# Optimization experiments

Measured on AMD Instinct MI355X. Metric: run time of the kernel, lower is better.

## Reference

```python
import math
import jax, jax.numpy as jnp
from jax import lax

D_MODEL = 1024
BATCH = 4
SEQ = 8192
DEPTH = 2

N_EVEN = (DEPTH + 1) // 2
N_ODD = DEPTH // 2
EPS = 1e-6

SSD_D_INNER = D_MODEL
SSD_HEAD_DIM = 64
SSD_N_HEADS = SSD_D_INNER // SSD_HEAD_DIM
SSD_N_GROUPS = 2
SSD_D_STATE = 128
SSD_CONV = 4
SSD_CHUNK = 128
SSD_CONV_DIM = SSD_D_INNER + 2 * SSD_N_GROUPS * SSD_D_STATE

S5_WIDTH = D_MODEL
S5_GROUP = 16
S5_N_GROUPS = S5_WIDTH // S5_GROUP
S5_STATE = 64

HYB_IN = SSD_D_INNER + SSD_CONV_DIM + SSD_N_HEADS + S5_WIDTH
HYB_OUT = SSD_D_INNER + S5_WIDTH

ATT_HEAD_DIM = 128
ATT_KV_HEADS = D_MODEL // ATT_HEAD_DIM
ATT_PATTERNS = ((128, 1), (512, 4), (2048, 16))
ATT_N_PAT = len(ATT_PATTERNS)
ATT_Q_HEADS = ATT_N_PAT * ATT_KV_HEADS
ATT_BLOCK = 128
ATT_QKV = (ATT_Q_HEADS + 2 * ATT_KV_HEADS) * ATT_HEAD_DIM
ATT_OUT = ATT_KV_HEADS * ATT_HEAD_DIM

FFN_HIDDEN = -((-8 * D_MODEL) // (3 * 256)) * 256


def rms_norm(x, g):
    x32 = x.astype(jnp.float32)
    y = x32 * lax.rsqrt(jnp.mean(x32 * x32, axis=-1, keepdims=True) + EPS)
    return (y * g.astype(jnp.float32)).astype(x.dtype)


def causal_dwconv(x, w, b):
    y = lax.conv_general_dilated(
        x, w[:, None, :].astype(x.dtype), window_strides=(1,),
        padding=[(w.shape[0] - 1, 0)], dimension_numbers=('NWC', 'WIO', 'NWC'),
        feature_group_count=x.shape[-1])
    return y + b.astype(x.dtype)


def ssd_scan(x, a, b, c):
    bs, l, h, p = x.shape
    g, n = b.shape[2], b.shape[3]
    r = h // g
    t = SSD_CHUNK
    nc = l // t
    xc = x.reshape(bs, nc, t, g, r, p)
    ac = jnp.cumsum(a.reshape(bs, nc, t, g, r), axis=2)
    bc = b.reshape(bs, nc, t, g, n)
    cc = c.reshape(bs, nc, t, g, n)
    causal = jnp.tril(jnp.ones((t, t), bool))[:, :, None, None]
    decay = jnp.exp(jnp.where(causal, ac[:, :, :, None] - ac[:, :, None, :], -jnp.inf))
    cb = jnp.einsum('bclgn,bcsgn->bclsg', cc, bc)
    y_diag = jnp.einsum('bclsg,bclsgr,bcsgrp->bclgrp', cb, decay, xc)
    decay_to_end = jnp.exp(ac[:, :, -1:] - ac)
    states = jnp.einsum('bcsgn,bcsgr,bcsgrp->bcgrpn', bc, decay_to_end, xc)
    chunk_decay = jnp.exp(ac[:, :, -1])

    def step(h_prev, inp):
        dec, st = inp
        return dec[..., None, None] * h_prev + st, h_prev

    h0 = jnp.zeros((bs, g, r, p, n), x.dtype)
    _, prev = lax.scan(step, h0, (jnp.moveaxis(chunk_decay, 1, 0), jnp.moveaxis(states, 1, 0)))
    prev = jnp.moveaxis(prev, 0, 1)
    y_off = jnp.einsum('bclgn,bcgrpn,bclgr->bclgrp', cc, prev, jnp.exp(ac))
    return (y_diag + y_off).reshape(bs, l, h, p)


def ssd_mixer(z, xbc, dt_raw, conv_w, conv_b, dt_bias, a_log, d_skip, norm_g):
    f32 = jnp.float32
    bs, l, _ = z.shape
    gn = SSD_N_GROUPS * SSD_D_STATE
    xbc = jax.nn.silu(causal_dwconv(xbc, conv_w, conv_b)).astype(f32)
    xs = xbc[..., :SSD_D_INNER].reshape(bs, l, SSD_N_HEADS, SSD_HEAD_DIM)
    bm = xbc[..., SSD_D_INNER:SSD_D_INNER + gn].reshape(bs, l, SSD_N_GROUPS, SSD_D_STATE)
    cm = xbc[..., SSD_D_INNER + gn:].reshape(bs, l, SSD_N_GROUPS, SSD_D_STATE)
    dt = jax.nn.softplus(dt_raw.astype(f32) + dt_bias.astype(f32))
    a = -jnp.exp(a_log.astype(f32))
    y = ssd_scan(xs * dt[..., None], dt * a, bm, cm) + d_skip.astype(f32)[:, None] * xs
    y = y.reshape(bs, l, SSD_D_INNER) * jax.nn.silu(z.astype(f32))
    yg = y.reshape(bs, l, SSD_N_GROUPS, SSD_D_INNER // SSD_N_GROUPS)
    yg = yg * lax.rsqrt(jnp.mean(yg * yg, axis=-1, keepdims=True) + EPS)
    return (yg.reshape(bs, l, SSD_D_INNER) * norm_g.astype(f32)).astype(z.dtype)


def complex_linear_combine(e1, e2):
    a1r, a1i, b1r, b1i = e1
    a2r, a2i, b2r, b2i = e2
    return (a2r * a1r - a2i * a1i, a2r * a1i + a2i * a1r,
            a2r * b1r - a2i * b1i + b2r, a2r * b1i + a2i * b1r + b2i)


def s5_mixer(u, lam_re, lam_im, log_dt, b_re, b_im, c_re, c_im, d_skip, glu_w, glu_b):
    f32 = jnp.float32
    bs, l, _ = u.shape
    lam_re, lam_im = lam_re.astype(f32), lam_im.astype(f32)
    dt = jnp.exp(log_dt.astype(f32))[:, None]
    mag = jnp.exp(lam_re * dt)
    a_re, a_im = mag * jnp.cos(lam_im * dt), mag * jnp.sin(lam_im * dt)
    den = lam_re * lam_re + lam_im * lam_im
    q_re = ((a_re - 1.0) * lam_re + a_im * lam_im) / den
    q_im = (a_im * lam_re - (a_re - 1.0) * lam_im) / den
    b_re, b_im = b_re.astype(f32), b_im.astype(f32)
    bb_re = q_re[..., None] * b_re - q_im[..., None] * b_im
    bb_im = q_re[..., None] * b_im + q_im[..., None] * b_re
    c_re, c_im = c_re.astype(f32), c_im.astype(f32)
    u_g = u.astype(f32).reshape(bs, l, S5_N_GROUPS, S5_GROUP)

    def run_sequence(us):
        bu_re = jnp.einsum('lgc,gpc->lgp', us, bb_re)
        bu_im = jnp.einsum('lgc,gpc->lgp', us, bb_im)
        ar = jnp.broadcast_to(a_re, bu_re.shape)
        ai = jnp.broadcast_to(a_im, bu_re.shape)
        _, _, h_re, h_im = lax.associative_scan(complex_linear_combine, (ar, ai, bu_re, bu_im), axis=0)
        return jnp.einsum('lgp,gcp->lgc', h_re, c_re) - jnp.einsum('lgp,gcp->lgc', h_im, c_im)

    y = lax.map(run_sequence, u_g)
    y = y + d_skip.astype(f32).reshape(S5_N_GROUPS, S5_GROUP) * u_g
    y = jax.nn.gelu(y.reshape(bs, l, S5_WIDTH), approximate=False)
    y = y * jax.nn.sigmoid(y @ glu_w.astype(f32) + glu_b.astype(f32))
    return y.astype(u.dtype)


def dilated_window_attention(q, k, v, window, dilation):
    bs, l, h, e = q.shape
    span = window // dilation
    unit = dilation * ATT_BLOCK
    lp = -(-l // unit) * unit
    m = lp // dilation
    nb = m // ATT_BLOCK

    def to_blocks(t):
        t = jnp.pad(t, ((0, 0), (0, lp - l), (0, 0), (0, 0))).reshape(bs, m, dilation, h, e)
        return jnp.swapaxes(t, 1, 2).reshape(bs, dilation, nb, ATT_BLOCK, h, e)

    def with_prev(t):
        prev = jnp.pad(t, ((0, 0), (0, 0), (1, 0), (0, 0), (0, 0), (0, 0)))[:, :, :-1]
        return jnp.concatenate([prev, t], axis=3)

    qb = to_blocks(q)
    kb = with_prev(to_blocks(k))
    vb = with_prev(to_blocks(v))
    s = jnp.einsum('brnqhe,brnkhe->brnhqk', qb, kb).astype(jnp.float32) * (e ** -0.5)
    qi = jnp.arange(ATT_BLOCK)[:, None]
    kj = jnp.arange(2 * ATT_BLOCK)[None, :]
    dist = ATT_BLOCK + qi - kj
    band = (dist >= 0) & (dist <= span)
    has_prev = jnp.arange(nb)[:, None, None] > 0
    valid = band[None] & (has_prev | (kj >= ATT_BLOCK)[None])
    s = jnp.where(valid[:, None], s, -jnp.inf)
    s_max = jnp.max(s, axis=-1, keepdims=True)
    p = jnp.exp(s - s_max)
    den = jnp.sum(p, axis=-1, keepdims=True)
    o = jnp.einsum('brnhqk,brnkhe->brnqhe', p / den, vb.astype(jnp.float32))
    lse = (s_max + jnp.log(den))[..., 0]
    o = jnp.swapaxes(o.reshape(bs, dilation, m, h, e), 1, 2).reshape(bs, lp, h, e)[:, :l]
    lse = jnp.swapaxes(jnp.swapaxes(lse, 3, 4).reshape(bs, dilation, m, h), 1, 2).reshape(bs, lp, h)[:, :l]
    return o, lse


def dilated_attention_mixer(h, w_qkv, w_o):
    bs, l, _ = h.shape
    nq = ATT_Q_HEADS * ATT_HEAD_DIM
    nk = ATT_KV_HEADS * ATT_HEAD_DIM
    qkv = h @ w_qkv
    q = qkv[..., :nq].reshape(bs, l, ATT_N_PAT, ATT_KV_HEADS, ATT_HEAD_DIM)
    k = qkv[..., nq:nq + nk].reshape(bs, l, ATT_KV_HEADS, ATT_HEAD_DIM)
    v = qkv[..., nq + nk:].reshape(bs, l, ATT_KV_HEADS, ATT_HEAD_DIM)
    outs, lses = [], []
    for i, (window, dilation) in enumerate(ATT_PATTERNS):
        o, lse = dilated_window_attention(q[:, :, i], k, v, window, dilation)
        outs.append(o)
        lses.append(lse)
    wts = jax.nn.softmax(jnp.stack(lses), axis=0)
    o = jnp.sum(wts[..., None] * jnp.stack(outs), axis=0)
    return o.reshape(bs, l, ATT_OUT).astype(h.dtype) @ w_o


def swiglu(h, w_in, w_out):
    g, u = jnp.split(h @ w_in, 2, axis=-1)
    return (jax.nn.silu(g) * u) @ w_out


def setup_inputs(seed: int = 0) -> dict:
    key = jax.random.key(seed)
    ks = jax.random.split(key, 32)
    f32 = jnp.float32

    def nrm(k, shape, scale):
        return jax.random.normal(k, shape, f32) * scale

    D = D_MODEL
    dt0 = jnp.exp(jax.random.uniform(ks[12], (N_EVEN, SSD_N_HEADS), f32, math.log(1e-3), math.log(1e-1)))
    lam_im = jnp.pi * jnp.arange(S5_STATE, dtype=f32)
    return {
        "x": nrm(ks[0], (BATCH, SEQ, D), 1.0),
        "c": nrm(ks[1], (BATCH, D), 1.0),
        "ada_w": nrm(ks[2], (DEPTH, D, 6 * D), 0.5 * D ** -0.5),
        "ada_b": nrm(ks[3], (DEPTH, 6 * D), 0.02),
        "mix_pre_g": 1.0 + nrm(ks[4], (DEPTH, D), 0.02),
        "mix_post_g": 1.0 + nrm(ks[5], (DEPTH, D), 0.02),
        "ffn_pre_g": 1.0 + nrm(ks[6], (DEPTH, D), 0.02),
        "ffn_post_g": 1.0 + nrm(ks[7], (DEPTH, D), 0.02),
        "ffn_w_in": nrm(ks[8], (DEPTH, D, 2 * FFN_HIDDEN), D ** -0.5),
        "ffn_w_out": nrm(ks[9], (DEPTH, FFN_HIDDEN, D), FFN_HIDDEN ** -0.5),
        "hyb_w_in": nrm(ks[10], (N_EVEN, D, HYB_IN), D ** -0.5),
        "ssd_conv_w": nrm(ks[11], (N_EVEN, SSD_CONV, SSD_CONV_DIM), SSD_CONV ** -0.5),
        "ssd_conv_b": nrm(ks[13], (N_EVEN, SSD_CONV_DIM), 0.02),
        "ssd_dt_bias": dt0 + jnp.log(-jnp.expm1(-dt0)),
        "ssd_a_log": jnp.log(jax.random.uniform(ks[14], (N_EVEN, SSD_N_HEADS), f32, 1.0, 16.0)),
        "ssd_d": 1.0 + nrm(ks[15], (N_EVEN, SSD_N_HEADS), 0.1),
        "ssd_norm_g": 1.0 + nrm(ks[16], (N_EVEN, SSD_D_INNER), 0.02),
        "s5_lambda_re": -0.5 + nrm(ks[17], (N_EVEN, S5_N_GROUPS, S5_STATE), 0.01),
        "s5_lambda_im": lam_im + nrm(ks[18], (N_EVEN, S5_N_GROUPS, S5_STATE), 0.01),
        "s5_log_dt": jax.random.uniform(ks[19], (N_EVEN, S5_N_GROUPS), f32, math.log(1e-3), math.log(1e-1)),
        "s5_b_re": nrm(ks[20], (N_EVEN, S5_N_GROUPS, S5_STATE, S5_GROUP), (2 * S5_GROUP) ** -0.5),
        "s5_b_im": nrm(ks[21], (N_EVEN, S5_N_GROUPS, S5_STATE, S5_GROUP), (2 * S5_GROUP) ** -0.5),
        "s5_c_re": nrm(ks[22], (N_EVEN, S5_N_GROUPS, S5_GROUP, S5_STATE), (2 * S5_STATE) ** -0.5),
# ... rest of the reference not shown
```

## Files before the change

kernel.hip:

```cpp
#include <hip/hip_runtime.h>
#include <hip/hip_cooperative_groups.h>
#include <cstdio>
#include <cstdint>
namespace cg = cooperative_groups;

#define LAS __attribute__((address_space(3)))
typedef unsigned short bf16;
typedef short bf16x8 __attribute__((ext_vector_type(8)));
typedef float f32x4 __attribute__((ext_vector_type(4)));
typedef unsigned u32x4 __attribute__((ext_vector_type(4)));
typedef unsigned u32x2 __attribute__((ext_vector_type(2)));

#ifndef N_LAUNCH_PER_PHASE
#define N_LAUNCH_PER_PHASE 0
#endif

constexpr int NTOK = 32768, DM = 1024, SEQ = 8192, NPH = 22;
constexpr float EPS = 1e-6f;
constexpr size_t MiB = 1u << 20;
constexpr size_t WS_MOD = 0;
constexpr size_t WS_A16 = 256 * 1024;
constexpr size_t WS_CD = 320 * 1024;
constexpr size_t WS_BAR = 512 * 1024;
constexpr size_t WS_LSE = 1 * MiB;
// ... 183 lines not shown
            else { const int j = col - 2560, gg = j >> 4, cp = j & 15, chunk = row >> 4, s = row & 15;
                   *(u32x4*)(ug + ((size_t)(gg * 2048 + chunk)) * 384 + s * 16 + cp) = pack8(v0, v1); }
        EPI_LOOP_END
    } };
struct EpiQKV { bf16* base;
    __device__ __forceinline__ void operator()(const f32x4 (&acc)[2][2][4][2], const Unit& u, int wr, int wc, int fr, int fq) const {
        EPI_LOOP_BEGIN
            const int sect = col >> 10, hh = (col >> 7) & 7, d = col & 127, b = row >> 13, t = row & 8191;
            *(u32x4*)(base + (((size_t)(sect * 4 + b) * 8 + hh) * 8192 + t) * 128 + d) = pack8(v0, v1);
        EPI_LOOP_END
    } };
struct EpiSwiglu { bf16* hid;
    __device__ __forceinline__ void operator()(const f32x4 (&acc)[2][2][4][2], const Unit& u, int wr, int wc, int fr, int fq) const {
#pragma unroll
        for (int ai = 0; ai < 2; ++ai)
#pragma unroll
            for (int m = 0; m < 4; ++m) { const int row = u.pm * BM + ai * HALF + wr * 64 + m * 16 + fr; const int col = u.pn * 128 + wc * 32 + 8 * fq;
                f32x4 r0, r1;
#pragma unroll
                for (int i = 0; i < 4; ++i) { r0[i] = siluf(acc[ai][0][m][0][i]) * acc[ai][1][m][0][i]; r1[i] = siluf(acc[ai][0][m][1][i]) * acc[ai][1][m][1][i]; }
                *(u32x4*)(hid + (size_t)row * 2816 + col) = pack8(r0, r1); }
    } };
struct EpiGlu { const bf16* y; const float* gb; bf16* ycat;
    __device__ __forceinline__ void operator()(const f32x4 (&acc)[2][2][4][2], const Unit& u, int wr, int wc, int fr, int fq) const {
        EPI_LOOP_BEGIN
            float yv[8]; unpack8(*(const u32x4*)(y + (size_t)row * 1024 + col), yv);
            const f32x4 b0 = *(const f32x4*)(gb + col), b1 = *(const f32x4*)(gb + col + 4); f32x4 r0, r1;
#pragma unroll
            for (int i = 0; i < 4; ++i) { r0[i] = yv[i] * sigmf(v0[i] + b0[i]); r1[i] = yv[4 + i] * sigmf(v1[i] + b1[i]); }
            *(u32x4*)(ycat + (size_t)row * 2048 + 1024 + col) = pack8(r0, r1);
            __builtin_amdgcn_sched_barrier(0);
        EPI_LOOP_END
    } };
struct EpiS5State { float* hloc;
    __device__ __forceinline__ void operator()(const f32x4 (&acc)[2][2][4][2], const Unit& u, int wr, int wc, int fr, int fq) const {
#pragma unroll
        for (int ai = 0; ai < 2; ++ai)
#pragma unroll
            for (int m = 0; m < 4; ++m) { const int row = u.pm * BM + ai * HALF + wr * 64 + m * 16 + fr; const int col = wc * 32 + 8 * fq;
                *(f32x4*)(hloc + (size_t)row * 128 + col) = acc[ai][0][m][0]; *(f32x4*)(hloc + (size_t)row * 128 + col + 4) = acc[ai][0][m][1]; }
    } };
struct EpiS5Y { const bf16* ug; const float* dsk; bf16* s5y;
    __device__ __forceinline__ void operator()(const f32x4 (&acc)[2][2][4][2], const Unit& u, int wr, int wc, int fr, int fq) const {
        EPI_LOOP_BEGIN
            const int gg = row >> 11, chunk = row & 2047, t = col >> 4, c0 = col & 15, tok = chunk * 16 + t, ch = gg * 16 + c0;
            f32x4 r0, r1;
#pragma unroll
            for (int i = 0; i < 4; ++i) { r0[i] = gelu_erf(v0[i]); r1[i] = gelu_erf(v1[i]); }
            *(u32x4*)(s5y + (size_t)tok * 1024 + ch) = pack8(r0, r1);
            __builtin_amdgcn_sched_barrier(0);
        EPI_LOOP_END
    } };
}

__device__ __forceinline__ void tr_item(const float* W, int N, int src_c0, bf16* WT, int K, int dst_r0, int k0, LAS float* scr, int lane) {
    f32x4 v[16];
    const int kr = lane >> 4, nc = (lane & 15) * 4;
#pragma unroll
    for (int i = 0; i < 16; ++i) v[i] = *(const f32x4*)(W + (size_t)(k0 + 4 * i + kr) * N + src_c0 + nc);
#pragma unroll
    for (int i = 0; i < 16; ++i) { LAS float* d = scr + (4 * i + kr) * 65 + nc; d[0] = v[i][0]; d[1] = v[i][1]; d[2] = v[i][2]; d[3] = v[i][3]; }
    LDS_WAIT(); __builtin_amdgcn_wave_barrier();
    const int c = lane & 7;
#pragma unroll
    for (int j = 0; j < 8; ++j) { const int n = (lane >> 3) + 8 * j; const LAS float* q = scr + (8 * c) * 65 + n;
        u32x4 o; o.x = pk2(q[0 * 65], q[1 * 65]); o.y = pk2(q[2 * 65], q[3 * 65]); o.z = pk2(q[4 * 65], q[5 * 65]); o.w = pk2(q[6 * 65], q[7 * 65]);
        *(u32x4*)(WT + (size_t)(dst_r0 + n) * K + k0 + 8 * c) = o; }
    LDS_WAIT(); __builtin_amdgcn_wave_barrier();
}

template <int MAP>
__device__ __forceinline__ void tr_matrix_item(const float* W, int N, bf16* WT, int K, int NR, int item, LAS float* scr, int lane) {
    const int nrb = NR / 64, kb = item / nrb, rb = item % nrb, r0 = rb * 64;
    int sc;
    if (MAP == 0) sc = r0;
    else if (MAP == 1) sc = r0 < 2560 ? r0 : r0 + 16;
    else { const int t = r0 >> 8, w = r0 & 255; sc = w < 128 ? 128 * t + w : 2816 + 128 * t + (w - 128); }
    tr_item(W, N, sc, WT, K, r0, kb * 64, scr, lane);
}

__device__ __forceinline__ void phase_prologue(const Params& P, LAS unsigned char* lds) {
    const int tid = threadIdx.x, lane = tid & 63, wave = __builtin_amdgcn_readfirstlane(tid >> 6);
    unsigned char* ws = P.ws;
    {
        const int g = blockIdx.x >> 2, q = blockIdx.x & 3;
        LAS float* pwr = (LAS float*)lds;
        LAS float* pwi = pwr + 17 * 64;
        LAS float* qq = pwi + 17 * 64;
        LAS float* bbr = qq + 128;
        LAS float* bbi = bbr + 1024;
        LAS float* ccr = bbi + 1024;
        LAS float* cci = ccr + 1024;
        LAS float* Kd = cci + 1024;
        LAS float* dsk = Kd + 4096;
        const float* lam_re = P.in[17]; const float* lam_im = P.in[18]; const float* log_dt = P.in[19];
        const float* b_re = P.in[20]; const float* b_im = P.in[21]; const float* c_re = P.in[22]; const float* c_im = P.in[23];
        if (tid < 16) dsk[tid] = P.in[24][g * 16 + tid];
        for (int e = tid; e < 17 * 64; e += 512) { const int p = e & 63, d = e >> 6; const float lre = lam_re[g * 64 + p], lim = lam_im[g * 64 + p], dt = expf(log_dt[g]);
            const float mag = expf(lre * dt * (float)d), ang = lim * dt * (float)d; pwr[d * 64 + p] = mag * cosf(ang); pwi[d * 64 + p] = mag * sinf(ang); }
        __syncthreads();
        if (tid < 64) {
            const int p = tid; const float lre = lam_re[g * 64 + p], lim = lam_im[g * 64 + p];
            const float are = pwr[64 + p], aim = pwi[64 + p], den = lre * lre + lim * lim;
            qq[2 * p] = ((are - 1.f) * lre + aim * lim) / den; qq[2 * p + 1] = (aim * lre - (are - 1.f) * lim) / den;
            if (q == 0) { float* a16 = (float*)(ws + WS_A16); a16[(g * 64 + p) * 2] = pwr[16 * 64 + p]; a16[(g * 64 + p) * 2 + 1] = pwi[16 * 64 + p]; }
        }
        __syncthreads();
        for (int e = tid; e < 1024; e += 512) { const int p = e >> 4, cp = e & 15; const float br = b_re[(g * 64 + p) * 16 + cp], bi = b_im[(g * 64 + p) * 16 + cp], qr = qq[2 * p], qi = qq[2 * p + 1];
            bbr[e] = qr * br - qi * bi; bbi[e] = qr * bi + qi * br;
            const int c = e >> 6, p2 = e & 63; ccr[e] = c_re[(g * 16 + c) * 64 + p2]; cci[e] = c_im[(g * 16 + c) * 64 + p2]; }
        __syncthreads();
        for (int e = tid; e < 1024; e += 512) { const int d = e >> 6, c = 4 * q + ((e >> 4) & 3), cp = e & 15; float s = 0.f;
            for (int p = 0; p < 64; ++p) { const float pr = pwr[d * 64 + p], pi = pwi[d * 64 + p], br = bbr[p * 16 + cp], bi = bbi[p * 16 + cp];
                const float tr = pr * br - pi * bi, ti = pr * bi + pi * br; s += ccr[c * 64 + p] * tr - cci[c * 64 + p] * ti; }
            Kd[(d * 16 + c) * 16 + cp] = s; }
        __syncthreads();
        bf16* toec = (bf16*)(ws + WS_TOEC) + (size_t)g * 256 * 384;
        for (int e = tid; e < 64 * 384; e += 512) { const int rl = e / 384, k = e % 384, t = rl >> 2, c = 4 * q + (rl & 3), n = t * 16 + c; float val;
            if (k < 256) { const int s = k >> 4, cp = k & 15; val = t >= s ? Kd[((t - s) * 16 + c) * 16 + cp] : 0.f; if (t == s && c == cp) val += dsk[c]; }
            else { const int j = k - 256, p = j & 63; const float pr = pwr[(t + 1) * 64 + p], pi = pwi[(t + 1) * 64 + p], cr = ccr[c * 64 + p], ci = cci[c * 64 + p];
                   val = j < 64 ? (cr * pr - ci * pi) : -(cr * pi + ci * pr); }
            toec[n * 384 + k] = (bf16)f2bf(val); }
        bf16* bpow = (bf16*)(ws + WS_BPOW) + (size_t)g * 256 * 256;
        for (int e = tid; e < 64 * 256; e += 512) { const int n = 64 * q + (e >> 8), k = e & 255; float val = 0.f;
            if (n < 128) { const int p = n & 63, s = k >> 4, cp = k & 15; const float pr = pwr[(15 - s) * 64 + p], pi = pwi[(15 - s) * 64 + p], br = bbr[p * 16 + cp], bi = bbi[p * 16 + cp];
                val = n < 64 ? (pr * br - pi * bi) : (pr * bi + pi * br); }
            bpow[n * 256 + k] = (bf16)f2bf(val); }
        __syncthreads();
    }
    const int bxi = (int)blockIdx.x, trwg = bxi < 64 ? bxi : bxi - 48;
    const int gw = (bxi >= 64 && bxi < 112) ? -1 : trwg * 8 + wave, NGW = ((int)gridDim.x - 48) * 8;
    {
        const float* cvec = P.in[1]; const float* ada_w = P.in[2]; const float* ada_b = P.in[3]; float* mod = (float*)(ws + WS_MOD);
        LAS float* part = (LAS float*)lds;
        LAS float* cond = part + 8 * 4 * 256;
        if ((int)blockIdx.x >= 64 && (int)blockIdx.x < 112) { for (int e = tid; e < 4096; e += 512) cond[e] = siluf(cvec[e]); __syncthreads(); }
        for (int it = (int)blockIdx.x - 64; it >= 0 && it < 48; it += gridDim.x) {
            const int li = it / 24, cb = it % 24, col = cb * 256 + 4 * lane;
            f32x4 a0 = {0.f, 0.f, 0.f, 0.f}, a1 = a0, a2 = a0, a3 = a0;
            const float* wp = ada_w + ((size_t)li * 1024 + wave * 128) * 6144 + col;
#pragma unroll 32
            for (int k = 0; k < 128; ++k) { const f32x4 w = *(const f32x4*)(wp + (size_t)k * 6144); const int kk = wave * 128 + k;
                a0 += w * cond[kk]; a1 += w * cond[1024 + kk]; a2 += w * cond[2048 + kk]; a3 += w * cond[3072 + kk]; }
            *(LAS f32x4*)(part + (wave * 4 + 0) * 256 + 4 * lane) = a0; *(LAS f32x4*)(part + (wave * 4 + 1) * 256 + 4 * lane) = a1;
            *(LAS f32x4*)(part + (wave * 4 + 2) * 256 + 4 * lane) = a2; *(LAS f32x4*)(part + (wave * 4 + 3) * 256 + 4 * lane) = a3;
            __syncthreads();
            { const int c = tid & 255, b0 = (tid >> 8) * 2;
#pragma unroll
              for (int bb = 0; bb < 2; ++bb) { float sacc = ada_b[li * 6144 + cb * 256 + c];
#pragma unroll
                  for (int w = 0; w < 8; ++w) sacc += part[(w * 4 + b0 + bb) * 256 + c];
                  mod[((size_t)li * 4 + b0 + bb) * 6144 + cb * 256 + c] = sacc; } }
            __syncthreads();
        }
    }
    {
        LAS float* scr = (LAS float*)lds + wave * (64 * 65);
        constexpr int I0 = 16 * 56, I1 = 16 * 16, I2 = 32 * 16, I3 = 16 * 88, I4 = 44 * 16, I5 = 16 * 80, I6 = 16 * 16;
        constexpr int NIT = I0 + I1 + I2 + 2 * I3 + 2 * I4 + I5 + I6;
        if (gw >= 0) for (int it = gw; it < NIT; it += NGW) {
            int r = it;
            if (r < I0) { tr_matrix_item<1>(P.in[10], 3600, (bf16*)(ws + WS_WHYBIN), 1024, 3584, r, scr, lane); continue; } r -= I0;
            if (r < I1) { tr_matrix_item<0>(P.in[25], 1024, (bf16*)(ws + WS_WGLU), 1024, 1024, r, scr, lane); continue; } r -= I1;
            if (r < I2) { tr_matrix_item<0>(P.in[27], 1024, (bf16*)(ws + WS_WHYBOUT), 2048, 1024, r, scr, lane); continue; } r -= I2;
            if (r < I3) { tr_matrix_item<2>(P.in[8], 5632, (bf16*)(ws + WS_WFFIN), 1024, 5632, r, scr, lane); continue; } r -= I3;
            if (r < I3) { tr_matrix_item<2>(P.in[8] + (size_t)1024 * 5632, 5632, (bf16*)(ws + WS_WFFIN) + (size_t)5632 * 1024, 1024, 5632, r, scr, lane); continue; } r -= I3;
            if (r < I4) { tr_matrix_item<0>(P.in[9], 1024, (bf16*)(ws + WS_WFFOUT), 2816, 1024, r, scr, lane); continue; } r -= I4;
            if (r < I4) { tr_matrix_item<0>(P.in[9] + (size_t)2816 * 1024, 1024, (bf16*)(ws + WS_WFFOUT) + (size_t)1024 * 2816, 2816, 1024, r, scr, lane); continue; } r -= I4;
            if (r < I5) { tr_matrix_item<0>(P.in[28], 5120, (bf16*)(ws + WS_WQKV), 1024, 5120, r, scr, lane); continue; } r -= I5;
            tr_matrix_item<0>(P.in[29], 1024, (bf16*)(ws + WS_WO), 1024, 1024, r, scr, lane);
        }
    }
}

template <int MODE, int XIN16, int XOUT16>
__device__ __forceinline__ void phase_norm(const Params& P, LAS unsigned char* lds, const void* xin_, void* xout_, const float* gpost, const float* modgt,
                                           const float* gpre, const float* modsc, const float* modsh) {
    const float* xin = (const float*)xin_; const bf16* xin16 = (const bf16*)xin_; float* xout = (float*)xout_; bf16* xout16 = (bf16*)xout_;
    const int tid = threadIdx.x, lane = tid & 63, wave = __builtin_amdgcn_readfirstlane(tid >> 6);
    unsigned char* ws = P.ws;
    LAS float* wdt = (LAS float*)lds;
    if (MODE == 0) {
        const float* W = P.in[10];
        for (int e = tid; e < 16 * 1024; e += 512) { const int k = e >> 4, o = e & 15; wdt[o * 1024 + k] = W[(size_t)k * 3600 + 2560 + o]; }
        __syncthreads();
    }
    const bf16* Y = (const bf16*)(ws + WS_Y); bf16* H = (bf16*)(ws + WS_H); float* dtraw = (float*)(ws + WS_DTRAW);
    const int gw = blockIdx.x * 8 + wave, NGW = gridDim.x * 8;
    f32x4 Gpost[4], Gpre[4];
#pragma unroll
    for (int j = 0; j < 4; ++j) { const int c = 4 * lane + 256 * j; if (MODE != 0) Gpost[j] = *(const f32x4*)(gpost + c); if (MODE != 2) Gpre[j] = *(const f32x4*)(gpre + c); }
    u32x2 c16[2][4], n16[2][4], yr[2][4], ny[2][4]; f32x4 c32[2][4], n32[2][4];
#define NORM_LOAD(R16, R32, YR, r0_) do { _Pragma("unroll") for (int rr_ = 0; rr_ < 2; ++rr_) { const size_t ro_ = (size_t)((r0_) + rr_ * NGW) * DM + 4 * lane; \
        _Pragma("unroll") for (int j_ = 0; j_ < 4; ++j_) { if (XIN16) R16[rr_][j_] = *(const u32x2*)(xin16 + ro_ + 256 * j_); else R32[rr_][j_] = *(const f32x4*)(xin + ro_ + 256 * j_); \
            if (MODE != 0) YR[rr_][j_] = *(const u32x2*)(Y + ro_ + 256 * j_); } } } while (0)
    NORM_LOAD(c16, c32, yr, gw);
    f32x4 Gt[4], Sc[4], Sh[4];
#pragma unroll 1
    for (int row0 = gw; row0 < NTOK; row0 += 2 * NGW) {
        if (row0 + 2 * NGW < NTOK) NORM_LOAD(n16, n32, ny, row0 + 2 * NGW);
        if (((row0 - gw) / (2 * NGW) & 1) == 0) {
            const int bq = row0 >> 13;
#pragma unroll
            for (int j = 0; j < 4; ++j) { const int c = 4 * lane + 256 * j; if (MODE != 0) Gt[j] = *(const f32x4*)(modgt + bq * 6144 + c);
                if (MODE != 2) { Sc[j] = *(const f32x4*)(modsc + bq * 6144 + c); Sh[j] = *(const f32x4*)(modsh + bq * 6144 + c); } } }
        f32x4 v[2][4];
#pragma unroll
        for (int rr = 0; rr < 2; ++rr)
#pragma unroll
            for (int j = 0; j < 4; ++j) { if (XIN16) v[rr][j] = (f32x4){bflo(c16[rr][j].x), bfhi(c16[rr][j].x), bflo(c16[rr][j].y), bfhi(c16[rr][j].y)}; else v[rr][j] = c32[rr][j]; }
#pragma unroll
        for (int rr = 0; rr < 2; ++rr) { const int row = row0 + rr * NGW;
        if (MODE != 0) {
            float s = 0.f;
#pragma unroll
            for (int j = 0; j < 4; ++j) { const f32x4 yy = {bflo(yr[rr][j].x), bfhi(yr[rr][j].x), bflo(yr[rr][j].y), bfhi(yr[rr][j].y)}; s += (yy[0] * yy[0] + yy[1] * yy[1]) + (yy[2] * yy[2] + yy[3] * yy[3]); }
            const float r1 = rsqrtf(wave_sum(s) * (1.f / DM) + EPS);
#pragma unroll
            for (int j = 0; j < 4; ++j) { const int c = 4 * lane + 256 * j; const f32x4 g = Gpost[j], gt = Gt[j];
                const f32x4 yy = {bflo(yr[rr][j].x), bfhi(yr[rr][j].x), bflo(yr[rr][j].y), bfhi(yr[rr][j].y)};
                v[rr][j] = v[rr][j] + gt * (yy * r1 * g);
                if (XOUT16) { u32x2 o; o.x = pk2(v[rr][j][0], v[rr][j][1]); o.y = pk2(v[rr][j][2], v[rr][j][3]); *(u32x2*)(xout16 + (size_t)row * DM + c) = o; }
                else *(f32x4*)(xout + (size_t)row * DM + c) = v[rr][j]; }
        }
        if (MODE != 2) {
            float s = 0.f;
// ... 165 lines not shown
#undef S5_RUN
    } else {
        const float* cd = (const float*)(P.ws + WS_CD);
        for (int it = (blockIdx.x - 32) * 512 + tid; it < 65536; it += (gridDim.x - 32) * 512) {
            const int off = (it & 1023) * 8, h = (it >> 10) & 15, b = it >> 14;
            bf16* S = (bf16*)(P.ws + WS_SSDST) + ((size_t)(b * 64) * 16 + h) * 8192 + off;
            const float* cdp = cd + (b * 64) * 16 + h;
            float run[8];
#pragma unroll
            for (int i = 0; i < 8; ++i) run[i] = 0.f;
            u32x4 ra[8], rb[8]; float da[8], db[8];
#define SSD_LD(R, D, c0_) do { _Pragma("unroll") for (int i_ = 0; i_ < 8; ++i_) { R[i_] = *(const u32x4*)(S + (size_t)((c0_) + i_) * 16 * 8192); D[i_] = cdp[((c0_) + i_) * 16]; } } while (0)
#define SSD_RUN(R, D, c0_) do { _Pragma("unroll") for (int i_ = 0; i_ < 8; ++i_) { float v_[8]; unpack8(R[i_], v_); \
            u32x4 o_; o_.x = pk2(run[0], run[1]); o_.y = pk2(run[2], run[3]); o_.z = pk2(run[4], run[5]); o_.w = pk2(run[6], run[7]); \
            *(u32x4*)(S + (size_t)((c0_) + i_) * 16 * 8192) = o_; \
            _Pragma("unroll") for (int e_ = 0; e_ < 8; ++e_) run[e_] = D[i_] * run[e_] + v_[e_]; } } while (0)
            SSD_LD(ra, da, 0);
#pragma unroll 1
            for (int c0 = 0; c0 < 64; c0 += 16) {
                SSD_LD(rb, db, c0 + 8);
                SSD_RUN(ra, da, c0);
                if (c0 + 16 < 64) SSD_LD(ra, da, c0 + 16);
                SSD_RUN(rb, db, c0 + 8);
            }
#undef SSD_LD
#undef SSD_RUN
        }
    }
}

__device__ __forceinline__ void ssd_out_unit(const Params& P, LAS unsigned char* lds, int unit) {
    const int tid = threadIdx.x, lane = tid & 63, wave = __builtin_amdgcn_readfirstlane(tid >> 6), fr = lane & 15, fq = lane >> 4;
    const int gq = unit & 1, c = (unit >> 1) & 63, b = unit >> 7, tok0 = b * SEQ + c * 128;
    const bf16* xbc = (const bf16*)(P.ws + WS_XBC); const bf16* Z = (const bf16*)(P.ws + WS_Z);
    bf16* ycat = (bf16*)P.out;
    LAS bf16* Cs = (LAS bf16*)lds;
    LAS bf16* CBs = (LAS bf16*)(lds + 34816);
    LAS bf16* Bs = (LAS bf16*)(lds + 69632);
    LAS bf16* XdT = (LAS bf16*)(lds + 69632);
    LAS unsigned* XdT32 = (LAS unsigned*)(lds + 69632);
    LAS float* DT = (LAS float*)(lds + 139264);
    LAS float* AC = (LAS float*)(lds + 143360);
    LAS float* SS = (LAS float*)(lds + 147456);
    ssd_dt_acum(P, DT, AC, tok0, gq * 8 + wave, wave, lane);
#pragma unroll
    for (int r = 0; r < 8; ++r) { const int it = tid + 512 * r, row = (it >> 4) & 127, g16 = it & 15, isC = it >> 11;
        const u32x4 v = *(const u32x4*)(xbc + (size_t)(tok0 + row) * 1536 + 1024 + isC * 256 + gq * 128 + g16 * 8);
        *(LAS u32x4*)((isC ? Cs : Bs) + row * 136 + g16 * 8) = v; }
    __syncthreads();
    {
        bf16x8 cf[4];
#pragma unroll
        for (int ks = 0; ks < 4; ++ks) cf[ks] = *(const LAS bf16x8*)(Cs + (16 * wave + fr) * 136 + 32 * ks + 8 * fq);
#pragma unroll
        for (int st = 0; st < 8; ++st) { f32x4 a = {0.f, 0.f, 0.f, 0.f};
#pragma unroll
            for (int ks = 0; ks < 4; ++ks) { const bf16x8 bfr = *(const LAS bf16x8*)(Bs + (16 * st + fr) * 136 + 32 * ks + 8 * fq); a = MFMA16(bfr, cf[ks], a); }
            u32x2 o; o.x = pk2(a[0], a[1]); o.y = pk2(a[2], a[3]); *(LAS u32x2*)(CBs + (16 * wave + fr) * 136 + 16 * st + 4 * fq) = o; }
    }
    __syncthreads();
#pragma unroll 1
    for (int pass = 0; pass < 2; ++pass) {
        {
            const int hl = wave >> 1, hh = 4 * pass + hl, h = gq * 8 + hh; const float d0 = DT[hh * 128 + 2 * lane], d1 = DT[hh * 128 + 2 * lane + 1];
#pragma unroll
            for (int it = 0; it < 4; ++it) { const int pg = 4 * (wave & 1) + it;
                const bf16* xp = xbc + (size_t)(tok0 + 2 * lane) * 1536 + h * 64 + pg * 8; float x0[8], x1[8]; unpack8(*(const u32x4*)xp, x0); unpack8(*(const u32x4*)(xp + 1536), x1);
                LAS unsigned* d = XdT32 + hl * (64 * 68) + (pg * 8) * 68 + lane;
#pragma unroll
                for (int e = 0; e < 8; ++e) d[e * 68] = pk2(x0[e] * d0, x1[e] * d1); }
        }
        bf16x8 pf[4][4];
        { const int h_ = gq * 8 + 4 * pass + (wave >> 1); const bf16* S_ = (const bf16*)(P.ws + WS_SSDST) + ((size_t)((b * 64 + c) * 16 + h_)) * 8192;
#pragma unroll
          for (int pt = 0; pt < 4; ++pt)
#pragma unroll
              for (int ks = 0; ks < 4; ++ks) pf[pt][ks] = __builtin_bit_cast(bf16x8, *(const u32x4*)(S_ + (16 * pt + fr) * 128 + 32 * ks + 8 * fq)); }
        __syncthreads();
        {
            const int hl = wave >> 1, hh = 4 * pass + hl, h = gq * 8 + hh, rh = wave & 1;
            LAS bf16* Xh = XdT + hl * (64 * 136);
            u32x2 zn[4];
#pragma unroll
            for (int pt = 0; pt < 4; ++pt) zn[pt] = *(const u32x2*)(Z + (size_t)(tok0 + 64 * rh + fr) * 1024 + h * 64 + 16 * pt + 4 * fq);
            const float dsk = P.in[15][h];
#pragma unroll 1
            for (int lt = 0; lt < 4; ++lt) {
                const int l0 = 64 * rh + 16 * lt, l = l0 + fr;
                const float acl = AC[hh * 128 + l];
                f32x4 yd[4], yo[4]; u32x2 zc[4];
#pragma unroll
                for (int pt = 0; pt < 4; ++pt) { yd[pt] = (f32x4){0.f, 0.f, 0.f, 0.f}; yo[pt] = yd[pt]; zc[pt] = zn[pt];
                    if (lt < 3) zn[pt] = *(const u32x2*)(Z + (size_t)(tok0 + l + 16) * 1024 + h * 64 + 16 * pt + 4 * fq); }
#pragma unroll
                for (int i = 0; i < 4; ++i) {
                    if (32 * i <= l0 + 15) {
                        float cbv[8]; unpack8(*(const LAS u32x4*)(CBs + l * 136 + 32 * i + 8 * fq), cbv);
                        const f32x4 as0 = *(const LAS f32x4*)(AC + hh * 128 + 32 * i + 8 * fq), as1 = *(const LAS f32x4*)(AC + hh * 128 + 32 * i + 8 * fq + 4);
                        float mv[8];
#pragma unroll
                        for (int j = 0; j < 4; ++j) { const int s0 = 32 * i + 8 * fq + j;
                            mv[j] = l >= s0 ? cbv[j] * __expf(acl - as0[j]) : 0.f; mv[4 + j] = l >= s0 + 4 ? cbv[4 + j] * __expf(acl - as1[j]) : 0.f; }
                        u32x4 mw; mw.x = pk2(mv[0], mv[1]); mw.y = pk2(mv[2], mv[3]); mw.z = pk2(mv[4], mv[5]); mw.w = pk2(mv[6], mv[7]);
                        const bf16x8 mf = __builtin_bit_cast(bf16x8, mw);
#pragma unroll
                        for (int pt = 0; pt < 4; ++pt) { const bf16x8 xf = *(const LAS bf16x8*)(Xh + (16 * pt + fr) * 136 + 32 * i + 8 * fq); yd[pt] = MFMA16(xf, mf, yd[pt]); }
                    }
                }
#pragma unroll
                for (int ks = 0; ks < 4; ++ks) { const bf16x8 cfr = *(const LAS bf16x8*)(Cs + l * 136 + 32 * ks + 8 * fq);
#pragma unroll
                    for (int pt = 0; pt < 4; ++pt) yo[pt] = MFMA16(pf[pt][ks], cfr, yo[pt]); }
                const float el = __expf(acl), rdt = 1.f / DT[hh * 128 + l];
                float ssq = 0.f;
#pragma unroll
                for (int pt = 0; pt < 4; ++pt) { const int p0 = 16 * pt + 4 * fq, ch = h * 64 + p0;
                    const u32x2 zr = zc[pt]; const float zv[4] = {bflo(zr.x), bfhi(zr.x), bflo(zr.y), bfhi(zr.y)};
                    float y[4];
#pragma unroll
                    for (int j = 0; j < 4; ++j) { const float xv = bf2f(Xh[(p0 + j) * 136 + l]) * rdt; y[j] = (yd[pt][j] + el * yo[pt][j] + dsk * xv) * siluf(zv[j]); ssq += y[j] * y[j]; }
                    u32x2 o; o.x = pk2(y[0], y[1]); o.y = pk2(y[2], y[3]); *(u32x2*)(ycat + (size_t)(tok0 + l) * 2048 + ch) = o; }
                ssq += __shfl_xor(ssq, 16); ssq += __shfl_xor(ssq, 32);
                if (fq == 0) SS[hh * 128 + l] = ssq;
            }
        }
        __syncthreads();
    }
    {
        const float* ng = P.in[16];
#pragma unroll 8
        for (int r = 0; r < 16; ++r) { const int it = tid + 512 * r, row = it >> 6, g8 = it & 63, ch = gq * 512 + g8 * 8;
            float sq = 0.f;
#pragma unroll
            for (int q = 0; q < 8; ++q) sq += SS[q * 128 + row];
            const float rs = rsqrtf(sq * (1.f / 512.f) + EPS);
            bf16* yp = ycat + (size_t)(tok0 + row) * 2048 + ch; float v[8]; unpack8(*(const u32x4*)yp, v);
            const f32x4 g0 = *(const f32x4*)(ng + ch), g1 = *(const f32x4*)(ng + ch + 4);
            u32x4 o; o.x = pk2(v[0] * rs * g0[0], v[1] * rs * g0[1]); o.y = pk2(v[2] * rs * g0[2], v[3] * rs * g0[3]); o.z = pk2(v[4] * rs * g1[0], v[5] * rs * g1[1]); o.w = pk2(v[6] * rs * g1[2], v[7] * rs * g1[3]);
            *(u32x4*)yp = o; }
    }
    __syncthreads();
}

template <int PAT>
__device__ __forceinline__ void attn_phase(unsigned char* wsp, LAS unsigned char* lds) {
    constexpr int DIL = PAT == 0 ? 1 : (PAT == 1 ? 4 : 16), NB = 64 / DIL;
    const int tid = threadIdx.x, lane = tid & 63, wave = __builtin_amdgcn_readfirstlane(tid >> 6), fr = lane & 15, fq = lane >> 4;
    const bf16* QH = (const bf16*)(wsp + WS_QKV); const bf16* KH = QH + (size_t)3 * NTOK * 1024; const bf16* VH = KH + (size_t)NTOK * 1024;
    bf16* O = (bf16*)(wsp + WS_O); float* LSE = (float*)(wsp + WS_LSE);
    LAS bf16* Ks = (LAS bf16*)lds;
    LAS unsigned* Vs32 = (LAS unsigned*)(lds + 69632);
    LAS bf16* VsT = (LAS bf16*)(lds + 69632);
    u32x4 kreg[4], vreg[2][2];
#define ATT_LOAD(bh_, r_, nb_) do { \
        { const int key = tid >> 2, q4 = tid & 3; const bf16* kp = KH + ((size_t)(bh_) * 8192 + (size_t)((nb_) * 128 + key) * DIL + (r_)) * 128 + q4 * 32; \
          _Pragma("unroll") for (int i_ = 0; i_ < 4; ++i_) kreg[i_] = *(const u32x4*)(kp + i_ * 8); } \
        { const bf16* vp = VH + ((size_t)(bh_) * 8192 + (size_t)((nb_) * 128 + 2 * lane) * DIL + (r_)) * 128 + 16 * wave; \
          _Pragma("unroll") for (int g_ = 0; g_ < 2; ++g_) { vreg[g_][0] = *(const u32x4*)(vp + g_ * 8); vreg[g_][1] = *(const u32x4*)(vp + (size_t)DIL * 128 + g_ * 8); } } } while (0)
#define ATT_ZERO() do { _Pragma("unroll") for (int i_ = 0; i_ < 4; ++i_) kreg[i_] = (u32x4){0u, 0u, 0u, 0u}; \
        _Pragma("unroll") for (int g_ = 0; g_ < 2; ++g_) { vreg[g_][0] = (u32x4){0u, 0u, 0u, 0u}; vreg[g_][1] = vreg[g_][0]; } } while (0)
#define ATT_STORE(slot_) do { \
        { const int key = tid >> 2, q4 = tid & 3; _Pragma("unroll") for (int i_ = 0; i_ < 4; ++i_) *(LAS u32x4*)(Ks + ((slot_) * 128 + key) * 136 + q4 * 32 + i_ * 8) = kreg[i_]; } \
        { const int sp = (slot_) * 64 + (kperm(2 * lane) >> 1); \
          _Pragma("unroll") for (int g_ = 0; g_ < 2; ++g_) { const u32x4 a_ = vreg[g_][0], c_ = vreg[g_][1]; LAS unsigned* vd = Vs32 + (16 * wave + 8 * g_) * 132 + sp; \
            vd[0] = pair_lo(a_.x, c_.x); vd[132] = pair_hi(a_.x, c_.x); vd[2 * 132] = pair_lo(a_.y, c_.y); vd[3 * 132] = pair_hi(a_.y, c_.y); \
            vd[4 * 132] = pair_lo(a_.z, c_.z); vd[5 * 132] = pair_hi(a_.z, c_.z); vd[6 * 132] = pair_lo(a_.w, c_.w); vd[7 * 132] = pair_hi(a_.w, c_.w); } } } while (0)
#pragma unroll 1
    for (int u0 = blockIdx.x * 8; u0 < 2048; u0 += gridDim.x * 8)
#pragma unroll 1
    for (int i = 0; i < 8; ++i) {
        const int unit = u0 + i, nblk = unit % NB, r = (unit / NB) % DIL, h = (unit >> 6) & 7, b = unit >> 9, bh = b * 8 + h;
        const int cs = i & 1, ps = cs ^ 1;
        const bool chain_start = (i == 0) || (nblk == 0);
        if (chain_start) {
            if (nblk > 0) ATT_LOAD(bh, r, nblk - 1); else ATT_ZERO();
            ATT_STORE(ps);
// ... 281 lines not shown
```

Baseline: 2.701 ms.

## Rebalance prologue work split and interleave SSD row tiles across waves

```diff
diff --git a/kernel.hip b/kernel.hip
--- a/kernel.hip
+++ b/kernel.hip
@@ -289,8 +289,8 @@
 __device__ __forceinline__ void phase_prologue(const Params& P, LAS unsigned char* lds) {
     const int tid = threadIdx.x, lane = tid & 63, wave = __builtin_amdgcn_readfirstlane(tid >> 6);
     unsigned char* ws = P.ws;
-    {
-        const int g = blockIdx.x >> 2, q = blockIdx.x & 3;
+    if (blockIdx.x < 64) {
+        const int g = blockIdx.x;
         LAS float* pwr = (LAS float*)lds;
         LAS float* pwi = pwr + 17 * 64;
         LAS float* qq = pwi + 17 * 64;
@@ -299,10 +299,8 @@
         LAS float* ccr = bbi + 1024;
         LAS float* cci = ccr + 1024;
         LAS float* Kd = cci + 1024;
-        LAS float* dsk = Kd + 4096;
         const float* lam_re = P.in[17]; const float* lam_im = P.in[18]; const float* log_dt = P.in[19];
         const float* b_re = P.in[20]; const float* b_im = P.in[21]; const float* c_re = P.in[22]; const float* c_im = P.in[23];
-        if (tid < 16) dsk[tid] = P.in[24][g * 16 + tid];
         for (int e = tid; e < 17 * 64; e += 512) { const int p = e & 63, d = e >> 6; const float lre = lam_re[g * 64 + p], lim = lam_im[g * 64 + p], dt = expf(log_dt[g]);
             const float mag = expf(lre * dt * (float)d), ang = lim * dt * (float)d; pwr[d * 64 + p] = mag * cosf(ang); pwi[d * 64 + p] = mag * sinf(ang); }
         __syncthreads();
@@ -310,45 +308,43 @@
             const int p = tid; const float lre = lam_re[g * 64 + p], lim = lam_im[g * 64 + p];
             const float are = pwr[64 + p], aim = pwi[64 + p], den = lre * lre + lim * lim;
             qq[2 * p] = ((are - 1.f) * lre + aim * lim) / den; qq[2 * p + 1] = (aim * lre - (are - 1.f) * lim) / den;
-            if (q == 0) { float* a16 = (float*)(ws + WS_A16); a16[(g * 64 + p) * 2] = pwr[16 * 64 + p]; a16[(g * 64 + p) * 2 + 1] = pwi[16 * 64 + p]; }
+            float* a16 = (float*)(ws + WS_A16); a16[(g * 64 + p) * 2] = pwr[16 * 64 + p]; a16[(g * 64 + p) * 2 + 1] = pwi[16 * 64 + p];
         }
         __syncthreads();
         for (int e = tid; e < 1024; e += 512) { const int p = e >> 4, cp = e & 15; const float br = b_re[(g * 64 + p) * 16 + cp], bi = b_im[(g * 64 + p) * 16 + cp], qr = qq[2 * p], qi = qq[2 * p + 1];
             bbr[e] = qr * br - qi * bi; bbi[e] = qr * bi + qi * br;
             const int c = e >> 6, p2 = e & 63; ccr[e] = c_re[(g * 16 + c) * 64 + p2]; cci[e] = c_im[(g * 16 + c) * 64 + p2]; }
         __syncthreads();
-        for (int e = tid; e < 1024; e += 512) { const int d = e >> 6, c = 4 * q + ((e >> 4) & 3), cp = e & 15; float s = 0.f;
+        for (int e = tid; e < 4096; e += 512) { const int d = e >> 8, c = (e >> 4) & 15, cp = e & 15; float s = 0.f;
             for (int p = 0; p < 64; ++p) { const float pr = pwr[d * 64 + p], pi = pwi[d * 64 + p], br = bbr[p * 16 + cp], bi = bbi[p * 16 + cp];
                 const float tr = pr * br - pi * bi, ti = pr * bi + pi * br; s += ccr[c * 64 + p] * tr - cci[c * 64 + p] * ti; }
-            Kd[(d * 16 + c) * 16 + cp] = s; }
+            Kd[e] = s; }
         __syncthreads();
         bf16* toec = (bf16*)(ws + WS_TOEC) + (size_t)g * 256 * 384;
-        for (int e = tid; e < 64 * 384; e += 512) { const int rl = e / 384, k = e % 384, t = rl >> 2, c = 4 * q + (rl & 3), n = t * 16 + c; float val;
-            if (k < 256) { const int s = k >> 4, cp = k & 15; val = t >= s ? Kd[((t - s) * 16 + c) * 16 + cp] : 0.f; if (t == s && c == cp) val += dsk[c]; }
+        for (int e = tid; e < 256 * 384; e += 512) { const int n = e / 384, k = e % 384, t = n >> 4, c = n & 15; float val;
+            if (k < 256) { const int s = k >> 4, cp = k & 15; val = t >= s ? Kd[((t - s) * 16 + c) * 16 + cp] : 0.f; if (t == s && c == cp) val += P.in[24][g * 16 + c]; }
             else { const int j = k - 256, p = j & 63; const float pr = pwr[(t + 1) * 64 + p], pi = pwi[(t + 1) * 64 + p], cr = ccr[c * 64 + p], ci = cci[c * 64 + p];
                    val = j < 64 ? (cr * pr - ci * pi) : -(cr * pi + ci * pr); }
-            toec[n * 384 + k] = (bf16)f2bf(val); }
+            toec[e] = (bf16)f2bf(val); }
         bf16* bpow = (bf16*)(ws + WS_BPOW) + (size_t)g * 256 * 256;
-        for (int e = tid; e < 64 * 256; e += 512) { const int n = 64 * q + (e >> 8), k = e & 255; float val = 0.f;
+        for (int e = tid; e < 256 * 256; e += 512) { const int n = e >> 8, k = e & 255; float val = 0.f;
             if (n < 128) { const int p = n & 63, s = k >> 4, cp = k & 15; const float pr = pwr[(15 - s) * 64 + p], pi = pwi[(15 - s) * 64 + p], br = bbr[p * 16 + cp], bi = bbi[p * 16 + cp];
                 val = n < 64 ? (pr * br - pi * bi) : (pr * bi + pi * br); }
-            bpow[n * 256 + k] = (bf16)f2bf(val); }
+            bpow[e] = (bf16)f2bf(val); }
         __syncthreads();
     }
-    const int bxi = (int)blockIdx.x, trwg = bxi < 64 ? bxi : bxi - 48;
-    const int gw = (bxi >= 64 && bxi < 112) ? -1 : trwg * 8 + wave, NGW = ((int)gridDim.x - 48) * 8;
+    const int tr0 = gridDim.x > 160 ? 112 : 0;
+    const int gw = ((int)blockIdx.x - tr0) * 8 + wave, NGW = ((int)gridDim.x - tr0) * 8;
     {
         const float* cvec = P.in[1]; const float* ada_w = P.in[2]; const float* ada_b = P.in[3]; float* mod = (float*)(ws + WS_MOD);
         LAS float* part = (LAS float*)lds;
-        LAS float* cond = part + 8 * 4 * 256;
-        if ((int)blockIdx.x >= 64 && (int)blockIdx.x < 112) { for (int e = tid; e < 4096; e += 512) cond[e] = siluf(cvec[e]); __syncthreads(); }
         for (int it = (int)blockIdx.x - 64; it >= 0 && it < 48; it += gridDim.x) {
             const int li = it / 24, cb = it % 24, col = cb * 256 + 4 * lane;
             f32x4 a0 = {0.f, 0.f, 0.f, 0.f}, a1 = a0, a2 = a0, a3 = a0;
             const float* wp = ada_w + ((size_t)li * 1024 + wave * 128) * 6144 + col;
-#pragma unroll 32
+#pragma unroll 16
             for (int k = 0; k < 128; ++k) { const f32x4 w = *(const f32x4*)(wp + (size_t)k * 6144); const int kk = wave * 128 + k;
-                a0 += w * cond[kk]; a1 += w * cond[1024 + kk]; a2 += w * cond[2048 + kk]; a3 += w * cond[3072 + kk]; }
+                a0 += w * siluf(cvec[kk]); a1 += w * siluf(cvec[1024 + kk]); a2 += w * siluf(cvec[2048 + kk]); a3 += w * siluf(cvec[3072 + kk]); }
             *(LAS f32x4*)(part + (wave * 4 + 0) * 256 + 4 * lane) = a0; *(LAS f32x4*)(part + (wave * 4 + 1) * 256 + 4 * lane) = a1;
             *(LAS f32x4*)(part + (wave * 4 + 2) * 256 + 4 * lane) = a2; *(LAS f32x4*)(part + (wave * 4 + 3) * 256 + 4 * lane) = a3;
             __syncthreads();
@@ -680,16 +676,16 @@
             LAS bf16* Xh = XdT + hl * (64 * 136);
             u32x2 zn[4];
 #pragma unroll
-            for (int pt = 0; pt < 4; ++pt) zn[pt] = *(const u32x2*)(Z + (size_t)(tok0 + 64 * rh + fr) * 1024 + h * 64 + 16 * pt + 4 * fq);
+            for (int pt = 0; pt < 4; ++pt) zn[pt] = *(const u32x2*)(Z + (size_t)(tok0 + 16 * rh + fr) * 1024 + h * 64 + 16 * pt + 4 * fq);
             const float dsk = P.in[15][h];
 #pragma unroll 1
             for (int lt = 0; lt < 4; ++lt) {
-                const int l0 = 64 * rh + 16 * lt, l = l0 + fr;
+                const int l0 = 16 * (2 * lt + ((lt ^ rh) & 1)), l = l0 + fr, l0n = 16 * (2 * (lt + 1) + (((lt + 1) ^ rh) & 1));
                 const float acl = AC[hh * 128 + l];
                 f32x4 yd[4], yo[4]; u32x2 zc[4];
 #pragma unroll
                 for (int pt = 0; pt < 4; ++pt) { yd[pt] = (f32x4){0.f, 0.f, 0.f, 0.f}; yo[pt] = yd[pt]; zc[pt] = zn[pt];
-                    if (lt < 3) zn[pt] = *(const u32x2*)(Z + (size_t)(tok0 + l + 16) * 1024 + h * 64 + 16 * pt + 4 * fq); }
+                    if (lt < 3) zn[pt] = *(const u32x2*)(Z + (size_t)(tok0 + l0n + fr) * 1024 + h * 64 + 16 * pt + 4 * fq); }
 #pragma unroll
                 for (int i = 0; i < 4; ++i) {
                     if (32 * i <= l0 + 15) {
```

After: 2.649 ms. About the same (-1.9%).
